# Kernel tuning notes

Hardware: AMD Instinct MI355X
Metric: run time of the kernel (lower is better)

Reference implementation:

```python
import math
import jax, jax.numpy as jnp
from jax import lax
import numpy as np

D_MODEL = 2048
BATCH = 4
SEQ = 2048
DEPTH = 2

MIX_W = 1024
CONV_W = 3
CONV_CH = MIX_W
S5_CH = MIX_W
S5_GROUP = 16
S5_GROUPS = S5_CH // S5_GROUP
S5_STATE = 64
SB_HEADS = 8
SB_BLOCK = 128
GLA_HEADS = 4
GLA_DK = MIX_W // 2 // GLA_HEADS
GLA_DV = MIX_W // GLA_HEADS
GLA_RANK = 16
GLA_TAU = 16.0
GLA_CHUNK = 16
D_FF = ((-(-8 * D_MODEL // 3)) + 255) // 256 * 256
DEEPNORM_ALPHA = (2.0 * DEPTH) ** 0.25
DEEPNORM_BETA = (8.0 * DEPTH) ** -0.25
IN_SPLITS = (CONV_CH, CONV_CH, CONV_CH,
             S5_CH,
             MIX_W, MIX_W, MIX_W,
             GLA_HEADS * GLA_DK, GLA_HEADS * GLA_DK,
             GLA_HEADS * GLA_DV, GLA_HEADS * GLA_DV,
             GLA_RANK,
             D_MODEL, D_MODEL, D_MODEL, D_MODEL)
IN_WIDTH = sum(IN_SPLITS)


def _layer_norm(x, eps=1e-5):
    x32 = x.astype(jnp.float32)
    mu = jnp.mean(x32, axis=-1, keepdims=True)
    var = jnp.mean(jnp.square(x32 - mu), axis=-1, keepdims=True)
    return ((x32 - mu) * lax.rsqrt(var + eps)).astype(x.dtype)


def _short_conv(b_gate, c_gate, x_in, conv_w):
    h = c_gate * x_in
    y = lax.conv_general_dilated(h, conv_w[:, None, :].astype(h.dtype), (1,), [(CONV_W - 1, 0)],
                                 dimension_numbers=('NWC', 'WIO', 'NWC'),
                                 feature_group_count=h.shape[-1])
    return b_gate * y


def _s5(u, lam_re, lam_im, b_re, b_im, c_re, c_im, d_skip, log_dt):
    f32 = jnp.float32
    bsz, seq, _ = u.shape
    u32 = u.astype(f32)
    ug = u32.reshape(bsz, seq, S5_GROUPS, S5_GROUP)
    lr, li = lam_re.astype(f32), lam_im.astype(f32)
    dt = jnp.exp(log_dt.astype(f32))[:, None]
    mag = jnp.exp(lr * dt)
    ang = li * dt
    ab_re, ab_im = mag * jnp.cos(ang), mag * jnp.sin(ang)
    den = lr * lr + li * li
    nr, ni = ab_re - 1.0, ab_im
    f_re = (nr * lr + ni * li) / den
    f_im = (ni * lr - nr * li) / den
    br, bi = b_re.astype(f32), b_im.astype(f32)
    bb_re = f_re[..., None] * br - f_im[..., None] * bi
    bb_im = f_re[..., None] * bi + f_im[..., None] * br
    xr = jnp.einsum('blgh,gph->blgp', ug, bb_re)
    xi = jnp.einsum('blgh,gph->blgp', ug, bb_im)
    a_re = jnp.broadcast_to(ab_re, xr.shape)
    a_im = jnp.broadcast_to(ab_im, xr.shape)

    def combine(e1, e2):
        a1r, a1i, b1r, b1i = e1
        a2r, a2i, b2r, b2i = e2
        return (a1r * a2r - a1i * a2i,
                a1r * a2i + a1i * a2r,
                a2r * b1r - a2i * b1i + b2r,
                a2r * b1i + a2i * b1r + b2i)

    _, _, sr, si = lax.associative_scan(combine, (a_re, a_im, xr, xi), axis=1)
    y = (jnp.einsum('blgp,ghp->blgh', sr, c_re.astype(f32))
         - jnp.einsum('blgp,ghp->blgh', si, c_im.astype(f32)))
    y = y.reshape(bsz, seq, S5_CH) + d_skip.astype(f32) * u32
    return y.astype(u.dtype)


def _stick_breaking(q, k, v):
    bsz, seq, nh, dh = q.shape
    q = q * dh ** -0.5
    outs = []
    for i in range(seq // SB_BLOCK):
        t0 = i * SB_BLOCK
        kv_len = t0 + SB_BLOCK
        q_blk = q[:, t0:kv_len]
        k_blk, v_blk = k[:, :kv_len], v[:, :kv_len]
        z = jnp.einsum('bthd,bshd->bhts', q_blk, k_blk).astype(jnp.float32)
        t_pos = t0 + jnp.arange(SB_BLOCK)[:, None]
        s_pos = jnp.arange(kv_len)[None, :]
        mask = s_pos < t_pos
        log_beta = jax.nn.log_sigmoid(z)
        log_1m = jnp.where(mask, jax.nn.log_sigmoid(-z), 0.0)
        tail = lax.cumsum(log_1m, axis=3, reverse=True) - log_1m
        w = jnp.where(mask, jnp.exp(log_beta + tail), 0.0)
        outs.append(jnp.einsum('bhts,bshd->bthd', w.astype(v.dtype), v_blk))
    return jnp.concatenate(outs, axis=1)


def _gla_chunked(q, k, v, log_a):
    f32 = jnp.float32
    bsz, seq, nh, dk = q.shape
    dv = v.shape[-1]
    n = seq // GLA_CHUNK

    def chunks(t):
        return t.astype(f32).reshape(bsz, n, GLA_CHUNK, nh, t.shape[-1]).transpose(0, 3, 1, 2, 4)

    qc = chunks(q) * dk ** -0.5
    kc, vc, la = chunks(k), chunks(v), chunks(log_a)
    b = jnp.cumsum(la, axis=3)
    causal = jnp.tril(jnp.ones((GLA_CHUNK, GLA_CHUNK), bool))
    diff = b[:, :, :, :, None, :] - b[:, :, :, None, :, :]
    decay = jnp.exp(jnp.where(causal[:, :, None], diff, -jnp.inf))
    scores = jnp.einsum('bhntk,bhnsk,bhntsk->bhnts', qc, kc, decay)
    o_intra = jnp.einsum('bhnts,bhnsv->bhntv', scores, vc)
    b_end = b[:, :, :, -1:, :]
    q_dec = qc * jnp.exp(b)
    k_dec = kc * jnp.exp(b_end - b)
    a_end = jnp.exp(b_end[:, :, :, 0, :])

    def step(state, inp):
        q_n, k_n, v_n, a_n = inp
        o_n = jnp.einsum('bhtk,bhkv->bhtv', q_n, state)
        state = a_n[..., None] * state + jnp.einsum('bhsk,bhsv->bhkv', k_n, v_n)
        return state, o_n

    xs = (jnp.moveaxis(q_dec, 2, 0), jnp.moveaxis(k_dec, 2, 0),
          jnp.moveaxis(vc, 2, 0), jnp.moveaxis(a_end, 2, 0))
    s0 = jnp.zeros((bsz, nh, dk, dv), f32)
    _, o_inter = lax.scan(step, s0, xs)
    o = o_intra + jnp.moveaxis(o_inter, 0, 2)
    return o.transpose(0, 2, 3, 1, 4).reshape(bsz, seq, nh, dv).astype(q.dtype)


def _hybrid_mixer(h, w_in, conv_w, w_conv_out, lam_re, lam_im, b_re, b_im, c_re, c_im, d_skip,
                  log_dt, w_s5_val, w_s5_gate, w_sb_out, gla_w_gate, gla_b_gate, gla_norm_g,
                  w_gla_out, w_o):
    bsz, seq, _ = h.shape
    proj = h @ w_in
    split_at = np.cumsum(IN_SPLITS)[:-1].tolist()
    (cv_b, cv_c, cv_x, s5_u, sb_q, sb_k, sb_v, gl_q, gl_k, gl_v, gl_r, gl_lr,
     g_conv, g_s5, g_sb, g_gla) = jnp.split(proj, split_at, axis=-1)

    def heads(t, nh):
        return t.reshape(bsz, seq, nh, -1)

    y_conv = _short_conv(cv_b, cv_c, cv_x, conv_w) @ w_conv_out
    s = jax.nn.gelu(_s5(s5_u, lam_re, lam_im, b_re, b_im, c_re, c_im, d_skip, log_dt))
    y_s5 = (s @ w_s5_val) * jax.nn.sigmoid(s @ w_s5_gate)
    o_sb = _stick_breaking(heads(sb_q, SB_HEADS), heads(sb_k, SB_HEADS), heads(sb_v, SB_HEADS))
    y_sb = o_sb.reshape(bsz, seq, MIX_W) @ w_sb_out
    log_a = jax.nn.log_sigmoid((gl_lr @ gla_w_gate + gla_b_gate).astype(jnp.float32)) / GLA_TAU
    o_gla = _gla_chunked(heads(gl_q, GLA_HEADS), heads(gl_k, GLA_HEADS), heads(gl_v, GLA_HEADS),
                         log_a.reshape(bsz, seq, GLA_HEADS, GLA_DK))
    o_gla = _layer_norm(o_gla) * gla_norm_g.reshape(GLA_HEADS, GLA_DV)
    y_gla = (o_gla.reshape(bsz, seq, MIX_W) * jax.nn.silu(gl_r)) @ w_gla_out
    merged = (jax.nn.sigmoid(g_conv) * y_conv + jax.nn.sigmoid(g_s5) * y_s5
              + jax.nn.sigmoid(g_sb) * y_sb + jax.nn.sigmoid(g_gla) * y_gla)
    return merged @ w_o


def setup_inputs(seed: int = 0) -> dict:
    key = jax.random.key(seed)
    ks = jax.random.split(key, 32)
    f32 = jnp.float32

    def nrm(i, shape, scale):
        return jax.random.normal(ks[i], shape, f32) * scale

    L, D = DEPTH, D_MODEL
    G, P, H = S5_GROUPS, S5_STATE, S5_GROUP
    return {
        'x': nrm(0, (BATCH, SEQ, D), 1.0),
        'c': nrm(1, (BATCH, D), 1.0),
        'ada_w': nrm(2, (L, D, 6 * D), 0.5 * D ** -0.5),
        'ada_b': nrm(3, (L, 6 * D), 0.02),
        'w_in': nrm(4, (L, D, IN_WIDTH), D ** -0.5),
        'conv_w': nrm(5, (L, CONV_W, CONV_CH), CONV_W ** -0.5),
        'w_conv_out': nrm(6, (L, CONV_CH, D), CONV_CH ** -0.5),
        's5_lam_re': -0.5 + nrm(7, (L, G, P), 0.01),
        's5_lam_im': jnp.pi * jnp.arange(P, dtype=f32) + nrm(8, (L, G, P), 0.01),
        's5_b_re': nrm(9, (L, G, P, H), (2 * H) ** -0.5),
        's5_b_im': nrm(10, (L, G, P, H), (2 * H) ** -0.5),
        's5_c_re': nrm(11, (L, G, H, P), P ** -0.5),
        's5_c_im': nrm(12, (L, G, H, P), P ** -0.5),
        's5_d': nrm(13, (L, S5_CH), 1.0),
        's5_log_dt': jax.random.uniform(ks[14], (L, G), f32, math.log(1e-3), math.log(1e-1)),
        'w_s5_val': nrm(15, (L, S5_CH, D), S5_CH ** -0.5),
        'w_s5_gate': nrm(16, (L, S5_CH, D), S5_CH ** -0.5),
        'w_sb_out': nrm(17, (L, MIX_W, D), MIX_W ** -0.5),
        'gla_w_gate': nrm(18, (L, GLA_RANK, GLA_HEADS * GLA_DK), GLA_RANK ** -0.5),
        'gla_b_gate': nrm(19, (L, GLA_HEADS * GLA_DK), 0.1),
        'gla_norm_g': 1.0 + nrm(20, (L, GLA_HEADS * GLA_DV), 0.02),
        'w_gla_out': nrm(21, (L, MIX_W, D), MIX_W ** -0.5),
        'w_o': nrm(22, (L, D, D), DEEPNORM_BETA * D ** -0.5),
        'ln1_g': 1.0 + nrm(23, (L, D), 0.02),
        'ln1_b': nrm(24, (L, D), 0.02),
        'ffn_w_gate': nrm(25, (L, D, D_FF), D ** -0.5),
        'ffn_w_up': nrm(26, (L, D, D_FF), D ** -0.5),
        'ffn_w_down': nrm(27, (L, D_FF, D), DEEPNORM_BETA * D_FF ** -0.5),
        'ln2_g': 1.0 + nrm(28, (L, D), 0.02),
        'ln2_b': nrm(29, (L, D), 0.02),
    }


def reference(x, c, ada_w, ada_b, w_in, conv_w, w_conv_out, s5_lam_re, s5_lam_im, s5_b_re, s5_b_im,
              s5_c_re, s5_c_im, s5_d, s5_log_dt, w_s5_val, w_s5_gate, w_sb_out, gla_w_gate,
              gla_b_gate, gla_norm_g, w_gla_out, w_o, ln1_g, ln1_b, ffn_w_gate, ffn_w_up,
              ffn_w_down, ln2_g, ln2_b):
    for l in range(DEPTH):
        mod = jax.nn.silu(c) @ ada_w[l] + ada_b[l]
        sh1, sc1, gt1, sh2, sc2, gt2 = [m[:, None, :] for m in jnp.split(mod, 6, axis=-1)]
        h = _layer_norm(x) * (1.0 + sc1) + sh1
        mix = _hybrid_mixer(h, w_in[l], conv_w[l], w_conv_out[l], s5_lam_re[l], s5_lam_im[l],
                            s5_b_re[l], s5_b_im[l], s5_c_re[l], s5_c_im[l], s5_d[l], s5_log_dt[l],
                            w_s5_val[l], w_s5_gate[l], w_sb_out[l], gla_w_gate[l], gla_b_gate[l],
                            gla_norm_g[l], w_gla_out[l], w_o[l])
        x = _layer_norm(DEEPNORM_ALPHA * x + gt1 * mix) * ln1_g[l] + ln1_b[l]
        h = _layer_norm(x) * (1.0 + sc2) + sh2
        ff = (jax.nn.silu(h @ ffn_w_gate[l]) * (h @ ffn_w_up[l])) @ ffn_w_down[l]
        x = _layer_norm(DEEPNORM_ALPHA * x + gt2 * ff) * ln2_g[l] + ln2_b[l]
    return x
```

## Files before the change

### kernel.hip

```cpp
#include <hip/hip_runtime.h>
#include <hip/hip_cooperative_groups.h>
#include <cstdio>
#include <cstdint>
namespace cg = cooperative_groups;

#define LAS __attribute__((address_space(3)))
typedef unsigned short bf16_t;
typedef short bf16x8 __attribute__((ext_vector_type(8)));
typedef short s16x4 __attribute__((ext_vector_type(4)));
typedef float f32x4 __attribute__((ext_vector_type(4)));
typedef unsigned u32x4 __attribute__((ext_vector_type(4)));
typedef unsigned u32x2 __attribute__((ext_vector_type(2)));

constexpr int DM = 2048, NB = 4, SEQ = 2048, MTOK = NB * SEQ, NPROJ = 18688, NIN = 18448, DFF = 5632, NGU = 2 * DFF;
constexpr int C_CVB = 0, C_CVC = 1024, C_CVX = 2048, C_S5U = 3072, C_SBQ = 4096, C_SBK = 5120, C_SBV = 6144, C_GLQ = 7168,
              C_GLK = 7680, C_GLV = 8192, C_GLR = 9216, C_GCONV = 10240, C_GS5 = 12288, C_GSB = 14336, C_GGLA = 16384, C_GLLR = 18432;
constexpr int BR_CONV = 0, BR_S5 = 1024, BR_SB = 2048, BR_GLA = 3072, NBR = 4096;
constexpr float ALPHA = 1.41421356237f;
constexpr float QSCALE = 0.08838834764831845f;

constexpr size_t MiB = 1u << 20;
constexpr size_t W_LAYER = 167 * MiB;
constexpr size_t WO_WIN = 0, WO_WBR = 73 * MiB, WO_WO = 93 * MiB, WO_WGU = 101 * MiB, WO_WD = 145 * MiB;
constexpr size_t WS_W = 0;
// ... 439 lines not shown
__device__ __forceinline__ void s5c_item(const bf16_t* P, const bf16_t* MROW, const bf16_t* SPREV, const float* dsk, bf16_t* BR, int wi, int lane) {
    const int g = wi >> 5, ct = wi & 31, c16 = lane & 15, q = lane >> 4;
    const int cc = ct * 16 + c16, b = cc >> 7, c = cc & 127;
    bf16x8 bf[12];
#pragma unroll
    for (int ks = 0; ks < 8; ++ks) bf[ks] = *(const bf16x8*)(P + (size_t)(b * SEQ + c * 16 + 2 * ks + (q >> 1)) * NPROJ + C_S5U + g * 16 + (q & 1) * 8);
    const bf16_t* sp = SPREV + ((size_t)(b * 128 + c) * 64 + g) * 128;
#pragma unroll
    for (int ks = 0; ks < 4; ++ks) bf[8 + ks] = *(const bf16x8*)(sp + 32 * ks + 8 * q);
    const bf16_t* Mg = MROW + (size_t)g * 256 * 384;
    const f32x4 dv = *(const f32x4*)(dsk + g * 16 + 4 * q);
#pragma unroll
    for (int i = 0; i < 16; ++i) { f32x4 acc = {0.f, 0.f, 0.f, 0.f};
        const bf16_t* mrow = Mg + (size_t)(16 * i + c16) * 384 + 8 * q;
#pragma unroll
        for (int ks = 0; ks < 8; ++ks) if (ks <= (i >> 1)) { const bf16x8 af = *(const bf16x8*)(mrow + 32 * ks); acc = MFMA16(af, bf[ks], acc); }
#pragma unroll
        for (int ks = 8; ks < 12; ++ks) { const bf16x8 af = *(const bf16x8*)(mrow + 32 * ks); acc = MFMA16(af, bf[ks], acc); }
        const size_t m = (size_t)b * SEQ + c * 16 + i;
        const u32x2 uw = *(const u32x2*)(P + m * NPROJ + C_S5U + g * 16 + 4 * q);
        const float y0 = acc[0] + dv[0] * lo16(uw.x), y1 = acc[1] + dv[1] * hi16(uw.x), y2 = acc[2] + dv[2] * lo16(uw.y), y3 = acc[3] + dv[3] * hi16(uw.y);
        u32x2 o; o.x = pk2(gelu_tanh(y0), gelu_tanh(y1)); o.y = pk2(gelu_tanh(y2), gelu_tanh(y3));
        *(u32x2*)(BR + m * NBR + BR_S5 + g * 16 + 4 * q) = o; }
}

__device__ __forceinline__ void stage_vt64(const bf16_t* P, size_t m0, int vcol0, bf16_t* VT, int tid) {
#pragma unroll
    for (int i = 0; i < 4; ++i) { const int id = tid + 512 * i, t = id >> 5, v8 = (id & 31) * 8;
        const u32x4 vv = *(const u32x4*)(P + (m0 + t) * NPROJ + vcol0 + v8);
        VT[(v8 + 0) * 72 + t] = (bf16_t)(vv.x & 0xffffu); VT[(v8 + 1) * 72 + t] = (bf16_t)(vv.x >> 16);
        VT[(v8 + 2) * 72 + t] = (bf16_t)(vv.y & 0xffffu); VT[(v8 + 3) * 72 + t] = (bf16_t)(vv.y >> 16);
        VT[(v8 + 4) * 72 + t] = (bf16_t)(vv.z & 0xffffu); VT[(v8 + 5) * 72 + t] = (bf16_t)(vv.z >> 16);
        VT[(v8 + 6) * 72 + t] = (bf16_t)(vv.w & 0xffffu); VT[(v8 + 7) * 72 + t] = (bf16_t)(vv.w >> 16); }
}

__device__ __forceinline__ void glaa_item(const bf16_t* P, const float* wgate, const float* bgate, float* BCUM, float* AEND, float* LCT, unsigned char* smem, int it, int tid) {
    const int bh = it >> 5, cn = it & 31, b = bh >> 2, h = bh & 3; const size_t m0 = (size_t)b * SEQ + cn * 64;
    const int lane = tid & 63, w = tid >> 6, c16 = lane & 15, q = lane >> 4;
    float* lrs = (float*)smem;
    float* part = (float*)(smem + 4096);
    bf16_t* KdT = (bf16_t*)(smem + 8192);
    bf16_t* VT = (bf16_t*)(smem + 8192 + 18432);
    if (tid < 128) { const int t = tid >> 1, hf = tid & 1; const u32x4 v = *(const u32x4*)(P + (m0 + t) * NPROJ + C_GLLR + hf * 8);
        float* d = lrs + t * 16 + hf * 8; d[0] = lo16(v.x); d[1] = hi16(v.x); d[2] = lo16(v.y); d[3] = hi16(v.y); d[4] = lo16(v.z); d[5] = hi16(v.z); d[6] = lo16(v.w); d[7] = hi16(v.w); }
    stage_vt64(P, m0, C_GLV + h * 256, VT, tid);
    __syncthreads();
    const int k = tid & 127, tg = tid >> 7;
    float wg[16];
#pragma unroll
    for (int r = 0; r < 16; ++r) wg[r] = wgate[r * 512 + h * 128 + k];
    const float bias = bgate[h * 128 + k];
    float bl[16]; float run = 0.f;
#pragma unroll
    for (int tt = 0; tt < 16; ++tt) { const float* lr = lrs + (16 * tg + tt) * 16; float z = bias;
#pragma unroll
        for (int r = 0; r < 16; ++r) z += lr[r] * wg[r];
        const float la = (fminf(z, 0.f) - __logf(1.f + __expf(-fabsf(z)))) * (1.f / 16.f);
        run += la; bl[tt] = run; }
    part[tg * 128 + k] = run;
    __syncthreads();
    float off = 0.f, bend = 0.f;
#pragma unroll
    for (int g2 = 0; g2 < 4; ++g2) { const float pv = part[g2 * 128 + k]; bend += pv; if (g2 < tg) off += pv; }
    if (tg == 0) AEND[(size_t)(bh * 32 + cn) * 128 + k] = __expf(bend);
    unsigned kd[8];
#pragma unroll
    for (int tt = 0; tt < 16; tt += 2) {
        const float b0 = bl[tt] + off, b1 = bl[tt + 1] + off; const size_t t0 = m0 + 16 * tg + tt;
        BCUM[t0 * 512 + h * 128 + k] = b0; BCUM[(t0 + 1) * 512 + h * 128 + k] = b1;
        const float k0v = bf2f(P[t0 * NPROJ + C_GLK + h * 128 + k]), k1v = bf2f(P[(t0 + 1) * NPROJ + C_GLK + h * 128 + k]);
        kd[tt >> 1] = pk2(k0v * __expf(bend - b0), k1v * __expf(bend - b1)); }
    { u32x4 w0, w1; w0.x = kd[0]; w0.y = kd[1]; w0.z = kd[2]; w0.w = kd[3]; w1.x = kd[4]; w1.y = kd[5]; w1.z = kd[6]; w1.w = kd[7];
      *(u32x4*)(KdT + k * 72 + 16 * tg) = w0; *(u32x4*)(KdT + k * 72 + 16 * tg + 8) = w1; }
    __syncthreads();
    float* out = LCT + (size_t)(bh * 32 + cn) * 32768;
#pragma unroll
    for (int vi = 0; vi < 2; ++vi) { const int vt = 2 * w + vi;
        const bf16x8 a0 = *(const bf16x8*)(VT + (16 * vt + c16) * 72 + 8 * q), a1 = *(const bf16x8*)(VT + (16 * vt + c16) * 72 + 32 + 8 * q);
#pragma unroll
        for (int kt = 0; kt < 8; ++kt) { f32x4 acc = {0.f, 0.f, 0.f, 0.f};
            const bf16x8 b0 = *(const bf16x8*)(KdT + (16 * kt + c16) * 72 + 8 * q), b1 = *(const bf16x8*)(KdT + (16 * kt + c16) * 72 + 32 + 8 * q);
            acc = MFMA16(a0, b0, acc); acc = MFMA16(a1, b1, acc);
#pragma unroll
            for (int j = 0; j < 4; ++j) out[(size_t)(16 * vt + 4 * q + j) * 128 + 16 * kt + c16] = acc[j]; } }
    __syncthreads();
}

__device__ __forceinline__ void glac_item(const bf16_t* P, const float* BCUM, const bf16_t* SNT, const float* gn, bf16_t* BR, unsigned char* smem, int it, int tid) {
    const int bh = it >> 5, cn = it & 31, b = bh >> 2, h = bh & 3; const size_t m0 = (size_t)b * SEQ + cn * 64;
    const int lane = tid & 63, w = tid >> 6, c16 = lane & 15, q = lane >> 4;
    bf16_t* Qd = (bf16_t*)smem;
    bf16_t* Ki = (bf16_t*)(smem + 17408);
    bf16_t* Pm = (bf16_t*)(smem + 34816);
    bf16_t* VT = (bf16_t*)(smem + 44032);
    float* st = (float*)(smem + 44032 + 36864);
    stage_vt64(P, m0, C_GLV + h * 256, VT, tid);
    { const int k = tid & 127, tg = tid >> 7;
#pragma unroll 4
      for (int tt = 0; tt < 16; ++tt) { const int t = 16 * tg + tt; const size_t m = m0 + t;
          const float bv = BCUM[m * 512 + h * 128 + k];
          const float qv = bf2f(P[m * NPROJ + C_GLQ + h * 128 + k]), kv = bf2f(P[m * NPROJ + C_GLK + h * 128 + k]);
          Qd[t * 136 + k] = (bf16_t)f2bf(qv * QSCALE * __expf(bv)); Ki[t * 136 + k] = (bf16_t)f2bf(kv * __expf(-bv)); } }
    __syncthreads();
#pragma unroll
    for (int ti = 0; ti < 2; ++ti) { const int tile = 2 * w + ti, tt = tile >> 2, stl = tile & 3; f32x4 acc = {0.f, 0.f, 0.f, 0.f};
        if (stl <= tt) {
#pragma unroll
            for (int ks = 0; ks < 4; ++ks) { const bf16x8 af = *(const bf16x8*)(Qd + (16 * tt + c16) * 136 + 32 * ks + 8 * q), bfr = *(const bf16x8*)(Ki + (16 * stl + c16) * 136 + 32 * ks + 8 * q);
                acc = MFMA16(af, bfr, acc); } }
#pragma unroll
        for (int j = 0; j < 4; ++j) { const int t = 16 * tt + 4 * q + j, s = 16 * stl + c16; Pm[t * 72 + s] = (bf16_t)f2bf((s <= t) ? acc[j] : 0.f); } }
    __syncthreads();
    {
        const int tt = w & 3, vt0 = 8 * (w >> 2);
        bf16x8 pa[2], qa[4];
#pragma unroll
        for (int ks = 0; ks < 2; ++ks) pa[ks] = *(const bf16x8*)(Pm + (16 * tt + c16) * 72 + 32 * ks + 8 * q);
#pragma unroll
        for (int ks = 0; ks < 4; ++ks) qa[ks] = *(const bf16x8*)(Qd + (16 * tt + c16) * 136 + 32 * ks + 8 * q);
        const bf16_t* Sg = SNT + (size_t)(bh * 32 + cn) * 32768;
        f32x4 o[8];
#pragma unroll
        for (int vi = 0; vi < 8; ++vi) { const int vt = vt0 + vi; f32x4 acc = {0.f, 0.f, 0.f, 0.f};
#pragma unroll
            for (int ks = 0; ks < 2; ++ks) { const bf16x8 bfr = *(const bf16x8*)(VT + (16 * vt + c16) * 72 + 32 * ks + 8 * q); acc = MFMA16(pa[ks], bfr, acc); }
#pragma unroll
            for (int ks = 0; ks < 4; ++ks) { const bf16x8 bfr = *(const bf16x8*)(Sg + (size_t)(16 * vt + c16) * 128 + 32 * ks + 8 * q); acc = MFMA16(qa[ks], bfr, acc); }
            o[vi] = acc; }
        float s1[4], s2[4];
#pragma unroll
        for (int j = 0; j < 4; ++j) { float a1 = 0.f, a2 = 0.f;
#pragma unroll
            for (int vi = 0; vi < 8; ++vi) { a1 += o[vi][j]; a2 += o[vi][j] * o[vi][j]; }
#pragma unroll
            for (int x = 1; x < 16; x <<= 1) { a1 += __shfl_xor(a1, x); a2 += __shfl_xor(a2, x); }
            s1[j] = a1; s2[j] = a2; }
        if (c16 == 0) {
#pragma unroll
            for (int j = 0; j < 4; ++j) { st[((w >> 2) * 64 + 16 * tt + 4 * q + j) * 2] = s1[j]; st[((w >> 2) * 64 + 16 * tt + 4 * q + j) * 2 + 1] = s2[j]; } }
        __syncthreads();
#pragma unroll
        for (int j = 0; j < 4; ++j) { const int t = 16 * tt + 4 * q + j;
            const float a1 = st[t * 2] + st[(64 + t) * 2], a2 = st[t * 2 + 1] + st[(64 + t) * 2 + 1];
            const float mean = a1 * (1.f / 256.f), var = a2 * (1.f / 256.f) - mean * mean, rstd = rsqrtf(var + 1e-5f);
            const size_t m = m0 + t;
#pragma unroll
            for (int vi = 0; vi < 8; ++vi) { const int v = 16 * (vt0 + vi) + c16;
                const float r = bf2f(P[m * NPROJ + C_GLR + h * 256 + v]);
                BR[m * NBR + BR_GLA + h * 256 + v] = (bf16_t)f2bf((o[vi][j] - mean) * rstd * gn[h * 256 + v] * siluf_(r)); } }
    }
    __syncthreads();
}

__device__ __forceinline__ void attn_unit(const bf16_t* P, bf16_t* BR, unsigned char* smem, int unit, int tid) {
    const int lane = tid & 63, w = tid >> 6, c16 = lane & 15, q = lane >> 4;
    bf16_t* Ks = (bf16_t*)smem;
    bf16_t* VT = (bf16_t*)(smem + 8704);
    const int bh = unit >> 3, pr = unit & 7, b = bh >> 3, h = bh & 7;
    for (int half = 0; half < 2; ++half) {
        const int qb = half ? 15 - pr : pr;
        const int tq = qb * 128 + 16 * w + c16;
        const size_t mq = (size_t)b * SEQ + tq;
        bf16x8 qf[4];
#pragma unroll
        for (int ks = 0; ks < 4; ++ks) qf[ks] = *(const bf16x8*)(P + mq * NPROJ + C_SBQ + h * 128 + 32 * ks + 8 * q);
        f32x4 o[8];
#pragma unroll
        for (int d = 0; d < 8; ++d) o[d] = (f32x4){0.f, 0.f, 0.f, 0.f};
        float R = 0.f;
        for (int kt = qb * 4 + 3; kt >= 0; --kt) {
            const int key0 = kt * 32;
            __syncthreads();
            { const int key = tid >> 4, d8 = (tid & 15) * 8; const size_t mk = (size_t)b * SEQ + key0 + key;
              const u32x4 kv = *(const u32x4*)(P + mk * NPROJ + C_SBK + h * 128 + d8);
              const u32x4 vv = *(const u32x4*)(P + mk * NPROJ + C_SBV + h * 128 + d8);
              *(u32x4*)(Ks + key * 136 + d8) = kv;
              VT[(d8 + 0) * 40 + key] = (bf16_t)(vv.x & 0xffffu); VT[(d8 + 1) * 40 + key] = (bf16_t)(vv.x >> 16);
              VT[(d8 + 2) * 40 + key] = (bf16_t)(vv.y & 0xffffu); VT[(d8 + 3) * 40 + key] = (bf16_t)(vv.y >> 16);
              VT[(d8 + 4) * 40 + key] = (bf16_t)(vv.z & 0xffffu); VT[(d8 + 5) * 40 + key] = (bf16_t)(vv.z >> 16);
              VT[(d8 + 6) * 40 + key] = (bf16_t)(vv.w & 0xffffu); VT[(d8 + 7) * 40 + key] = (bf16_t)(vv.w >> 16); }
            __syncthreads();
            if (key0 > qb * 128 + 16 * w + 15) continue;
            f32x4 s0 = {0.f, 0.f, 0.f, 0.f}, s1 = {0.f, 0.f, 0.f, 0.f};
#pragma unroll
            for (int ks = 0; ks < 4; ++ks) { const bf16x8 a0 = *(const bf16x8*)(Ks + c16 * 136 + 32 * ks + 8 * q), a1 = *(const bf16x8*)(Ks + (16 + c16) * 136 + 32 * ks + 8 * q);
                s0 = MFMA16(a0, qf[ks], s0); s1 = MFMA16(a1, qf[ks], s1); }
            float z0[4], z1[4], c0[4], c1[4]; bool v0[4], v1[4];
#pragma unroll
            for (int j = 0; j < 4; ++j) { const int sp = key0 + 4 * q + j; z0[j] = s0[j] * QSCALE; z1[j] = s1[j] * QSCALE; v0[j] = sp < tq; v1[j] = (sp + 16) < tq;
                c0[j] = v0[j] ? softplusf_(z0[j]) : 0.f; c1[j] = v1[j] ? softplusf_(z1[j]) : 0.f; }
            c0[2] += c0[3]; c0[1] += c0[2]; c0[0] += c0[1]; c1[2] += c1[3]; c1[1] += c1[2]; c1[0] += c1[1];
            const float T0 = c0[0], T1 = c1[0];
            const float a0x = __shfl_xor(T0, 16), b0x = T0 + a0x, cc0 = __shfl_xor(b0x, 32);
            const float a1x = __shfl_xor(T1, 16), b1x = T1 + a1x, cc1 = __shfl_xor(b1x, 32);
            const float after0 = ((q & 1) ? 0.f : a0x) + ((q & 2) ? 0.f : cc0), after1 = ((q & 1) ? 0.f : a1x) + ((q & 2) ? 0.f : cc1);
            const float all0 = b0x + cc0, all1 = b1x + cc1;
            const float base1 = R + after1, base0 = R + all1 + after0;
            float w0[4], w1[4];
#pragma unroll
            for (int j = 0; j < 4; ++j) { w0[j] = v0[j] ? __expf(z0[j] - (c0[j] + base0)) : 0.f; w1[j] = v1[j] ? __expf(z1[j] - (c1[j] + base1)) : 0.f; }
            R += all0 + all1;
            union { bf16x8 v; unsigned u[4]; } wf;
            wf.u[0] = pk2(w0[0], w0[1]); wf.u[1] = pk2(w0[2], w0[3]); wf.u[2] = pk2(w1[0], w1[1]); wf.u[3] = pk2(w1[2], w1[3]);
#pragma unroll
            for (int dt = 0; dt < 8; ++dt) { const int d = 16 * dt + c16;
                union { bf16x8 v; s16x4 hlf[2]; } af;
                af.hlf[0] = *(const s16x4*)(VT + d * 40 + 4 * q); af.hlf[1] = *(const s16x4*)(VT + d * 40 + 16 + 4 * q);
                o[dt] = MFMA16(af.v, wf.v, o[dt]); }
        }
#pragma unroll
        for (int dt = 0; dt < 8; ++dt) { u32x2 ov; ov.x = pk2(o[dt][0], o[dt][1]); ov.y = pk2(o[dt][2], o[dt][3]);
            *(u32x2*)(BR + mq * NBR + BR_SB + h * 128 + 16 * dt + 4 * q) = ov; }
    }
    __syncthreads();
}


#define XB_TMO      128
#define XB_XCNT(j)  (256  + 64 * (j))
#define XB_XSUB(j)  (1280 + 64 * (j))
#define XB_XGEN(j)  (2304 + 64 * (j))
#define XB_TOP      3328
#define XB_TOPGEN   3392
#define XCD_BAR_WORDS 3456
#define XB_SPIN_CAP (1u << 22)
__device__ __forceinline__ unsigned xb_ld(unsigned* p)              { return __hip_atomic_load(p, __ATOMIC_RELAXED, __HIP_MEMORY_SCOPE_AGENT); }
__device__ __forceinline__ unsigned xb_add(unsigned* p, unsigned v) { return __hip_atomic_fetch_add(p, v, __ATOMIC_RELAXED, __HIP_MEMORY_SCOPE_AGENT); }
__device__ __forceinline__ unsigned xb_xcc_id() { return (unsigned)__builtin_amdgcn_s_getreg((3 << 11) | 20) & 0xFu; }
#define XB_SPIN(cond, bar) do { unsigned _sp = 0; while (cond) { __builtin_amdgcn_s_sleep(1); \
    if ((++_sp & 255u) == 0u) { if (xb_ld(&(bar)[XB_TMO])) break; if (_sp > XB_SPIN_CAP) { atomicAdd(&(bar)[XB_TMO], 1u); break; } } } } while (0)
struct XcdBarrier { unsigned* bar; unsigned x; volatile LAS unsigned* st; };
__device__ __forceinline__ XcdBarrier xcd_barrier_post(unsigned* bar, volatile LAS unsigned* st) {
    XcdBarrier b; b.bar = bar; b.x = xb_xcc_id(); b.st = st;
    if (threadIdx.x == 0) (void)xb_add(&bar[XB_XCNT(b.x)], 1u);
    return b;
}
__device__ __forceinline__ void xcd_barrier_complete(unsigned* bar, unsigned x, unsigned& nloc, unsigned& nx) {
    const unsigned G = gridDim.x * gridDim.y * gridDim.z;
    unsigned sum, cnt, mine, sp = 0u;
    for (;;) {
        sum = 0u; cnt = 0u; mine = 0u;
#pragma unroll
        for (unsigned j = 0; j < 16; ++j) { const unsigned c = xb_ld(&bar[XB_XCNT(j)]); sum += c; cnt += (c > 0u) ? 1u : 0u; mine = (j == x) ? c : mine; }
        if (sum == G) break;
        __builtin_amdgcn_s_sleep(1);
        if ((++sp & 255u) == 0u) { if (xb_ld(&bar[XB_TMO])) break; if (sp > XB_SPIN_CAP) { atomicAdd(&bar[XB_TMO], 1u); break; } }
    }
    nloc = mine > 0u ? mine : 1u; nx = cnt > 0u ? cnt : 1u;
}
__device__ __forceinline__ void xcd_barrier(const XcdBarrier& b) {
    asm volatile("s_waitcnt vmcnt(0)" ::: "memory");
    __syncthreads();
    if (threadIdx.x == 0) {
        unsigned* bar = b.bar;
        __builtin_amdgcn_s_waitcnt(0);
        unsigned nloc = b.st[0], nx = b.st[1];
        if (nloc == 0u) { xcd_barrier_complete(bar, b.x, nloc, nx); b.st[0] = nloc; b.st[1] = nx; }
        const unsigned old = xb_add(&bar[XB_XSUB(b.x)], 1u);
        const unsigned gen = old / nloc;
        if (old + 1u == (gen + 1u) * nloc) {
            __builtin_amdgcn_fence(__ATOMIC_RELEASE, "agent");
            asm volatile("s_waitcnt vmcnt(0)" ::: "memory");
            const unsigned og = xb_add(&bar[XB_TOP], 1u);
            const unsigned tg = og / nx;
            if (og + 1u == (tg + 1u) * nx) xb_add(&bar[XB_TOPGEN], 1u);
            else XB_SPIN(xb_ld(&bar[XB_TOPGEN]) == tg, bar);
            __builtin_amdgcn_fence(__ATOMIC_ACQUIRE, "agent");
            xb_add(&bar[XB_XGEN(b.x)], 1u);
            asm volatile("s_waitcnt vmcnt(0)" ::: "memory");
        } else {
            XB_SPIN(xb_ld(&bar[XB_XGEN(b.x)]) == gen, bar);
            __builtin_amdgcn_fence(__ATOMIC_ACQUIRE, "agent");
            asm volatile("s_waitcnt vmcnt(0)" ::: "memory");
        }
    }
    __syncthreads();
}

constexpr int NPH = 23;
__global__ void __launch_bounds__(512, 2) mk_fwd(Args a) {
    extern __shared__ __attribute__((aligned(16))) unsigned char smem[];
    cg::grid_group grid = cg::this_grid();
    int tid = threadIdx.x, lane = tid & 63, wave = __builtin_amdgcn_readfirstlane(tid >> 6);
    int G = gridDim.x, bid = blockIdx.x, gw = bid * 8 + wave, ngw = G * 8;
    LAS unsigned char* lds = (LAS unsigned char*)smem;
    unsigned char* ws = a.ws;
    float* MOD = (float*)(ws + WS_MOD);
    bf16_t* H = (bf16_t*)(ws + WS_H); bf16_t* PROJ = (bf16_t*)(ws + WS_PROJ); bf16_t* ACT = (bf16_t*)(ws + WS_ACT);
    bf16_t* BR = (bf16_t*)(ws + WS_BR); float* Y = (float*)(ws + WS_Y); bf16_t* MBF = (bf16_t*)(ws + WS_MB); float* X1 = (float*)(ws + WS_X1);
    float* SLOC = (float*)(ws + WS_SLOC); bf16_t* SPREV = (bf16_t*)(ws + WS_SPREV); float* BCUM = (float*)(ws + WS_BCUM);
    float* AEND = (float*)(ws + WS_AEND); float* LCT = (float*)(ws + WS_LCT); bf16_t* SNT = (bf16_t*)(ws + WS_SNT);
    const int lo = a.ph_lo, hi = a.ph_hi;
    volatile LAS unsigned* xst = (volatile LAS unsigned*)(lds + LDS_BYTES - 64);
    if (tid == 0) { xst[0] = 0u; xst[1] = 0u; }
    __syncthreads();
    XcdBarrier xbar = xcd_barrier_post((unsigned*)(ws + WS_CTL), xst);
#define IN(k) (lo <= (k) && (k) < hi)
#define SEAM(k) do { if (IN(k) && IN((k) + 1)) { if ((k) == 0) grid.sync(); else xcd_barrier(xbar); } FRESH(); } while (0)
#define FRESH() do { tid = threadIdx.x; asm volatile("" : "+v"(tid)); lane = tid & 63; wave = __builtin_amdgcn_readfirstlane(tid >> 6); bid = blockIdx.x; asm volatile("" : "+s"(bid)); G = gridDim.x; asm volatile("" : "+s"(G)); gw = bid * 8 + wave; ngw = G * 8; } while (0)

    if (IN(0)) {
        {
            float* sc = (float*)smem;
            for (int i = tid; i < NB * DM; i += 512) sc[i] = siluf_(a.in[I_C][i]);
            __syncthreads();
            for (int it = bid; it < 384; it += G) p0_adaln_item(a, smem, it, tid);
            __syncthreads();
        }
        for (int it = bid; it < 128; it += G) p0_s5pre_item(a, smem, it, tid);
        __syncthreads();
        p0_transposes(a, smem, gw, ngw, wave, lane);
        __syncthreads();
    }
    SEAM(0);

    for (int l = 0; l < 2; ++l) {
        const int pb = 1 + 11 * l;
        const unsigned char* wl = ws + WS_W + (size_t)l * W_LAYER;
        const unsigned char* s5w = ws + WS_S5M + (size_t)l * S5_LAYER;
        const float* modl = MOD + (size_t)l * 4 * 12288;
        const float* xin = l == 0 ? a.in[I_X] : a.out;
        if (IN(pb + 0) && l == 0) ln_phase(xin, nullptr, nullptr, nullptr, modl + 2048, modl, H, gw, ngw, lane);
        if (l == 0) SEAM(pb + 0);
        if (IN(pb + 1)) { pg8::Gemm g{H, (const bf16_t*)(wl + WO_WIN), DM, DM, DM}; pg8::StaticOrder S; S.init(MTOK, NPROJ, G, bid);
            pg8::EpiBf16 E{PROJ, NPROJ}; pg8::gemm_phase(lds, g, S, E, tid); }
        SEAM(pb + 1);
        if (IN(pb + 2)) {
            for (int u = bid; u < 256; u += G) attn_unit(PROJ, BR, smem, u, tid);
            for (int it = bid; it < 512; it += G) glaa_item(PROJ, a.in[I_GLAWG] + (size_t)l * 16 * 512, a.in[I_GLABG] + l * 512, BCUM, AEND, LCT, smem, it, tid);
            for (int it = gw; it < 2048; it += ngw) s5a_item(PROJ, (const bf16_t*)(s5w + S5O_MIN), SLOC, it, lane);
            for (int it = bid; it < 2048; it += G) conv_item(PROJ, BR, a.in[I_CONVW] + (size_t)l * 3 * 1024, it, tid);
        }
        SEAM(pb + 2);
        if (IN(pb + 3)) {
            for (int it = bid; it < 32 + 1024; it += G) {
                if (it < 32) { const int idx = it * 512 + tid, b = idx >> 12, g = (idx >> 6) & 63, p = idx & 63;
                    const float2 ab = ((const float2*)(s5w + S5O_A16))[g * 64 + p]; float sr = 0.f, si = 0.f;
#pragma unroll 4
                    for (int c = 0; c < 128; ++c) { const size_t base = ((size_t)(b * 128 + c) * 64 + g) * 128;
                        SPREV[base + p] = (bf16_t)f2bf(sr); SPREV[base + 64 + p] = (bf16_t)f2bf(si);
                        const float lr = SLOC[base + p], li = SLOC[base + 64 + p];
                        const float nr = ab.x * sr - ab.y * si + lr, ni = ab.x * si + ab.y * sr + li; sr = nr; si = ni; } }
                else { const int idx = (it - 32) * 512 + tid, bh = idx >> 15, e = idx & 32767, k = e & 127; float s = 0.f;
#pragma unroll 4
                    for (int cn = 0; cn < 32; ++cn) { const size_t base = (size_t)(bh * 32 + cn);
                        SNT[base * 32768 + e] = (bf16_t)f2bf(s);
                        s = AEND[base * 128 + k] * s + LCT[base * 32768 + e]; } }
            }
        }
        SEAM(pb + 3);
        if (IN(pb + 4)) {
            for (int it = bid; it < 512; it += G) glac_item(PROJ, BCUM, SNT, a.in[I_GLANG] + l * 1024, BR, smem, it, tid);
            for (int it = gw; it < 2048; it += ngw) s5c_item(PROJ, (const bf16_t*)(s5w + S5O_MROW), SPREV, a.in[I_S5D] + l * 1024, BR, it, lane);
        }
        SEAM(pb + 4);
        if (IN(pb + 5)) { pg8::Gemm g{BR, (const bf16_t*)(wl + WO_WBR), NBR, 1024, 1024}; pg8::BranchOrder S{G, bid};
            pg8::EpiBranch E{PROJ, Y, MBF}; pg8::gemm_phase(lds, g, S, E, tid); }
        SEAM(pb + 5);
        if (IN(pb + 6)) { pg8::Gemm g{MBF, (const bf16_t*)(wl + WO_WO), DM, DM, DM}; pg8::StaticOrder S; S.init(MTOK, DM, G, bid);
            pg8::EpiResid E{xin, modl + 2 * 2048, Y}; pg8::gemm_phase(lds, g, S, E, tid); }
        SEAM(pb + 6);
        if (IN(pb + 7)) ln_phase(Y, a.in[I_LN1G] + l * DM, a.in[I_LN1B] + l * DM, X1, modl + 4 * 2048, modl + 3 * 2048, H, gw, ngw, lane);
        SEAM(pb + 7);
        if (IN(pb + 8)) { pg8::Gemm g{H, (const bf16_t*)(wl + WO_WGU), DM, DM, DM}; pg8::StaticOrder S; S.init(MTOK, NGU, G, bid);
            pg8::EpiGateUp E{ACT}; pg8::gemm_phase(lds, g, S, E, tid); }
        SEAM(pb + 8);
        if (IN(pb + 9)) { pg8::Gemm g{ACT, (const bf16_t*)(wl + WO_WD), DFF, DFF, DFF}; pg8::StaticOrder S; S.init(MTOK, DM, G, bid);
            pg8::EpiResid E{X1, modl + 5 * 2048, Y}; pg8::gemm_phase(lds, g, S, E, tid); }
        SEAM(pb + 9);
        if (IN(pb + 10)) { const float* modn = MOD + (size_t)(l + 1) * 4 * 12288;
            ln_phase(Y, a.in[I_LN2G] + l * DM, a.in[I_LN2B] + l * DM, a.out, l == 0 ? modn + 2048 : nullptr, l == 0 ? modn : nullptr, H, gw, ngw, lane); }
        if (l == 0) SEAM(pb + 10);
    }
#undef IN
#undef SEAM
}

#ifndef MK_SPLIT
#define MK_SPLIT 0
#endif
extern "C" void kernel_launch(void* const* d_in, const int* in_sizes, int n_in, void* d_out, int out_size, void* d_ws, size_t ws_size, hipStream_t stream) {
    static int grid = 0;
    if (grid == 0) {
        if (n_in != 30 || ws_size < WS_END) { fprintf(stderr, "kernel_launch: unexpected n_in %d or ws_size %zu (< %zu)\n", n_in, ws_size, (size_t)WS_END); grid = -1; return; }
        int dev = 0, cus = 0, per_cu = 0;
        hipGetDevice(&dev); hipDeviceGetAttribute(&cus, hipDeviceAttributeMultiprocessorCount, dev);
        if (hipFuncSetAttribute((const void*)mk_fwd, hipFuncAttributeMaxDynamicSharedMemorySize, LDS_BYTES) != hipSuccess) { fprintf(stderr, "kernel_launch: hipFuncSetAttribute failed\n"); grid = -1; return; }
        if (hipOccupancyMaxActiveBlocksPerMultiprocessor(&per_cu, (const void*)mk_fwd, 512, LDS_BYTES) != hipSuccess || per_cu < 1) { fprintf(stderr, "kernel_launch: occupancy query says %d\n", per_cu); per_cu = 1; }
        (void)hipGetLastError();
        grid = cus > 256 ? 256 : cus;
    }
    if (grid < 0) return;
    if (hipMemsetAsync((char*)d_ws + WS_CTL, 0, CTL_BYTES, stream) != hipSuccess) { fprintf(stderr, "memset failed\n"); return; }
    Args a{};
    for (int i = 0; i < 30; ++i) a.in[i] = (const float*)d_in[i];
    a.out = (float*)d_out; a.ws = (unsigned char*)d_ws;
#if MK_SPLIT
    for (int ph = 0; ph < NPH; ++ph) { a.ph_lo = ph; a.ph_hi = ph + 1; hipLaunchKernelGGL(mk_fwd, dim3(grid), dim3(512), LDS_BYTES, stream, a); }
#else
    a.ph_lo = 0; a.ph_hi = NPH;
    void* args[] = {&a};
    hipError_t e = hipLaunchCooperativeKernel((const void*)mk_fwd, dim3(grid), dim3(512), args, LDS_BYTES, stream);
    if (e != hipSuccess) fprintf(stderr, "cooperative launch failed: %s (grid %d)\n", hipGetErrorString(e), grid);
#endif
}
```

Baseline: 4.400 ms.

## Double-buffer stick-breaking attention K/V tiles with 64-key blocks and swizzled V

Restructures the stick-breaking attention loop to process 64 keys per iteration instead of 32, using double-buffered LDS tiles with register prefetch of the next K/V block so there is one barrier per iteration instead of two. The V transpose is XOR-swizzled to reduce LDS bank conflicts, and softplus/exp switch to exp2/log2 intrinsics. Masking is applied only on diagonal tiles via a templated helper. Also adds compile-time phase-repetition macros for profiling, which are inactive by default. The larger LDS footprint and register use could lower occupancy, and skipping max-subtraction in the softplus is a numerical risk.

```diff
diff --git a/kernel.hip b/kernel.hip
--- a/kernel.hip
+++ b/kernel.hip
@@ -615,11 +615,44 @@
     __syncthreads();
 }
 
+template <bool MASKED>
+__device__ __forceinline__ void sb_weights(const f32x4 (&s)[4], int key0, int tq, int q, float& R, bf16x8& wA, bf16x8& wB) {
+    constexpr float SC2 = QSCALE * 1.4426950408889634f;
+    float z[4][4], c[4][4];
+#pragma unroll
+    for (int sb = 0; sb < 4; ++sb)
+#pragma unroll
+        for (int j = 0; j < 4; ++j) { z[sb][j] = s[sb][j] * SC2; const float sp = __builtin_amdgcn_logf(1.f + __builtin_amdgcn_exp2f(z[sb][j]));
+            c[sb][j] = (!MASKED || (key0 + 16 * sb + 4 * q + j) < tq) ? sp : 0.f; }
+    float aft[4], all[4];
+#pragma unroll
+    for (int sb = 0; sb < 4; ++sb) { c[sb][2] += c[sb][3]; c[sb][1] += c[sb][2]; c[sb][0] += c[sb][1];
+        const float T = c[sb][0], ax = __shfl_xor(T, 16), bx = T + ax, cx = __shfl_xor(bx, 32);
+        aft[sb] = ((q & 1) ? 0.f : ax) + ((q & 2) ? 0.f : cx); all[sb] = bx + cx; }
+    float base[4];
+    base[3] = R + aft[3]; base[2] = R + all[3] + aft[2]; base[1] = R + all[3] + all[2] + aft[1]; base[0] = R + all[3] + all[2] + all[1] + aft[0];
+    R += (all[0] + all[1]) + (all[2] + all[3]);
+    float wv[4][4];
+#pragma unroll
+    for (int sb = 0; sb < 4; ++sb)
+#pragma unroll
+        for (int j = 0; j < 4; ++j) { const float e = __builtin_amdgcn_exp2f(z[sb][j] - (c[sb][j] + base[sb]));
+            wv[sb][j] = (!MASKED || (key0 + 16 * sb + 4 * q + j) < tq) ? e : 0.f; }
+    union { bf16x8 v; unsigned u[4]; } a, b;
+    a.u[0] = pk2(wv[0][0], wv[0][1]); a.u[1] = pk2(wv[0][2], wv[0][3]); a.u[2] = pk2(wv[1][0], wv[1][1]); a.u[3] = pk2(wv[1][2], wv[1][3]);
+    b.u[0] = pk2(wv[2][0], wv[2][1]); b.u[1] = pk2(wv[2][2], wv[2][3]); b.u[2] = pk2(wv[3][0], wv[3][1]); b.u[3] = pk2(wv[3][2], wv[3][3]);
+    wA = a.v; wB = b.v;
+}
+
 __device__ __forceinline__ void attn_unit(const bf16_t* P, bf16_t* BR, unsigned char* smem, int unit, int tid) {
     const int lane = tid & 63, w = tid >> 6, c16 = lane & 15, q = lane >> 4;
-    bf16_t* Ks = (bf16_t*)smem;
-    bf16_t* VT = (bf16_t*)(smem + 8704);
+    bf16_t* KsB = (bf16_t*)smem;
+    bf16_t* VTB = (bf16_t*)(smem + 34816);
     const int bh = unit >> 3, pr = unit & 7, b = bh >> 3, h = bh & 7;
+    const int lkey = tid >> 4, ld8 = (tid & 15) * 8;
+    const int keyA = lkey ^ (4 * (tid & 15)), keyB = keyA ^ 32;
+    const bf16_t* Kg = P + (size_t)b * SEQ * NPROJ + C_SBK + h * 128 + ld8;
+    const bf16_t* Vg = P + (size_t)b * SEQ * NPROJ + C_SBV + h * 128 + ld8;
     for (int half = 0; half < 2; ++half) {
         const int qb = half ? 15 - pr : pr;
         const int tq = qb * 128 + 16 * w + c16;
@@ -631,45 +664,42 @@
 #pragma unroll
         for (int d = 0; d < 8; ++d) o[d] = (f32x4){0.f, 0.f, 0.f, 0.f};
         float R = 0.f;
-        for (int kt = qb * 4 + 3; kt >= 0; --kt) {
-            const int key0 = kt * 32;
+        const int nt = 2 * qb + 2;
+        u32x4 pk0, pk1, pv0, pv1;
+        { const size_t r0 = (size_t)((nt - 1) * 64 + lkey) * NPROJ, r1 = r0 + (size_t)32 * NPROJ;
+          pk0 = *(const u32x4*)(Kg + r0); pk1 = *(const u32x4*)(Kg + r1); pv0 = *(const u32x4*)(Vg + r0); pv1 = *(const u32x4*)(Vg + r1); }
+        for (int it = 0; it < nt; ++it) {
+            const int kt = nt - 1 - it, key0 = kt * 64;
+            bf16_t* Ks = KsB + (it & 1) * 8704; bf16_t* VT = VTB + (it & 1) * 9216;
+            *(u32x4*)(Ks + lkey * 136 + ld8) = pk0; *(u32x4*)(Ks + (32 + lkey) * 136 + ld8) = pk1;
+            { bf16_t* vd = VT + ld8 * 72 + keyA;
+              vd[0 * 72] = (bf16_t)(pv0.x & 0xffffu); vd[1 * 72] = (bf16_t)(pv0.x >> 16); vd[2 * 72] = (bf16_t)(pv0.y & 0xffffu); vd[3 * 72] = (bf16_t)(pv0.y >> 16);
+              vd[4 * 72] = (bf16_t)(pv0.z & 0xffffu); vd[5 * 72] = (bf16_t)(pv0.z >> 16); vd[6 * 72] = (bf16_t)(pv0.w & 0xffffu); vd[7 * 72] = (bf16_t)(pv0.w >> 16);
+              vd = VT + ld8 * 72 + keyB;
+              vd[0 * 72] = (bf16_t)(pv1.x & 0xffffu); vd[1 * 72] = (bf16_t)(pv1.x >> 16); vd[2 * 72] = (bf16_t)(pv1.y & 0xffffu); vd[3 * 72] = (bf16_t)(pv1.y >> 16);
+              vd[4 * 72] = (bf16_t)(pv1.z & 0xffffu); vd[5 * 72] = (bf16_t)(pv1.z >> 16); vd[6 * 72] = (bf16_t)(pv1.w & 0xffffu); vd[7 * 72] = (bf16_t)(pv1.w >> 16); }
             __syncthreads();
-            { const int key = tid >> 4, d8 = (tid & 15) * 8; const size_t mk = (size_t)b * SEQ + key0 + key;
-              const u32x4 kv = *(const u32x4*)(P + mk * NPROJ + C_SBK + h * 128 + d8);
-              const u32x4 vv = *(const u32x4*)(P + mk * NPROJ + C_SBV + h * 128 + d8);
-              *(u32x4*)(Ks + key * 136 + d8) = kv;
-              VT[(d8 + 0) * 40 + key] = (bf16_t)(vv.x & 0xffffu); VT[(d8 + 1) * 40 + key] = (bf16_t)(vv.x >> 16);
-              VT[(d8 + 2) * 40 + key] = (bf16_t)(vv.y & 0xffffu); VT[(d8 + 3) * 40 + key] = (bf16_t)(vv.y >> 16);
-              VT[(d8 + 4) * 40 + key] = (bf16_t)(vv.z & 0xffffu); VT[(d8 + 5) * 40 + key] = (bf16_t)(vv.z >> 16);
-              VT[(d8 + 6) * 40 + key] = (bf16_t)(vv.w & 0xffffu); VT[(d8 + 7) * 40 + key] = (bf16_t)(vv.w >> 16); }
-            __syncthreads();
-            if (key0 > qb * 128 + 16 * w + 15) continue;
-            f32x4 s0 = {0.f, 0.f, 0.f, 0.f}, s1 = {0.f, 0.f, 0.f, 0.f};
-#pragma unroll
-            for (int ks = 0; ks < 4; ++ks) { const bf16x8 a0 = *(const bf16x8*)(Ks + c16 * 136 + 32 * ks + 8 * q), a1 = *(const bf16x8*)(Ks + (16 + c16) * 136 + 32 * ks + 8 * q);
-                s0 = MFMA16(a0, qf[ks], s0); s1 = MFMA16(a1, qf[ks], s1); }
-            float z0[4], z1[4], c0[4], c1[4]; bool v0[4], v1[4];
-#pragma unroll
-            for (int j = 0; j < 4; ++j) { const int sp = key0 + 4 * q + j; z0[j] = s0[j] * QSCALE; z1[j] = s1[j] * QSCALE; v0[j] = sp < tq; v1[j] = (sp + 16) < tq;
-                c0[j] = v0[j] ? softplusf_(z0[j]) : 0.f; c1[j] = v1[j] ? softplusf_(z1[j]) : 0.f; }
-            c0[2] += c0[3]; c0[1] += c0[2]; c0[0] += c0[1]; c1[2] += c1[3]; c1[1] += c1[2]; c1[0] += c1[1];
-            const float T0 = c0[0], T1 = c1[0];
-            const float a0x = __shfl_xor(T0, 16), b0x = T0 + a0x, cc0 = __shfl_xor(b0x, 32);
-            const float a1x = __shfl_xor(T1, 16), b1x = T1 + a1x, cc1 = __shfl_xor(b1x, 32);
-            const float after0 = ((q & 1) ? 0.f : a0x) + ((q & 2) ? 0.f : cc0), after1 = ((q & 1) ? 0.f : a1x) + ((q & 2) ? 0.f : cc1);
-            const float all0 = b0x + cc0, all1 = b1x + cc1;
-            const float base1 = R + after1, base0 = R + all1 + after0;
-            float w0[4], w1[4];
-#pragma unroll
-            for (int j = 0; j < 4; ++j) { w0[j] = v0[j] ? __expf(z0[j] - (c0[j] + base0)) : 0.f; w1[j] = v1[j] ? __expf(z1[j] - (c1[j] + base1)) : 0.f; }
-            R += all0 + all1;
-            union { bf16x8 v; unsigned u[4]; } wf;
-            wf.u[0] = pk2(w0[0], w0[1]); wf.u[1] = pk2(w0[2], w0[3]); wf.u[2] = pk2(w1[0], w1[1]); wf.u[3] = pk2(w1[2], w1[3]);
-#pragma unroll
-            for (int dt = 0; dt < 8; ++dt) { const int d = 16 * dt + c16;
-                union { bf16x8 v; s16x4 hlf[2]; } af;
-                af.hlf[0] = *(const s16x4*)(VT + d * 40 + 4 * q); af.hlf[1] = *(const s16x4*)(VT + d * 40 + 16 + 4 * q);
-                o[dt] = MFMA16(af.v, wf.v, o[dt]); }
+            if (it + 1 < nt) { const size_t r0 = (size_t)((kt - 1) * 64 + lkey) * NPROJ, r1 = r0 + (size_t)32 * NPROJ;
+                pk0 = *(const u32x4*)(Kg + r0); pk1 = *(const u32x4*)(Kg + r1); pv0 = *(const u32x4*)(Vg + r0); pv1 = *(const u32x4*)(Vg + r1); }
+            const int tmin = qb * 128 + 16 * w;
+            if (key0 <= tmin + 15) {
+                f32x4 s[4];
+#pragma unroll
+                for (int sb = 0; sb < 4; ++sb) s[sb] = (f32x4){0.f, 0.f, 0.f, 0.f};
+#pragma unroll
+                for (int ks = 0; ks < 4; ++ks)
+#pragma unroll
+                    for (int sb = 0; sb < 4; ++sb) { const bf16x8 af = *(const bf16x8*)(Ks + (16 * sb + c16) * 136 + 32 * ks + 8 * q); s[sb] = MFMA16(af, qf[ks], s[sb]); }
+                bf16x8 wA, wB;
+                if (key0 + 64 <= tmin) sb_weights<false>(s, key0, tq, q, R, wA, wB);
+                else sb_weights<true>(s, key0, tq, q, R, wA, wB);
+#pragma unroll
+                for (int dt = 0; dt < 8; ++dt) { const int m = (2 * dt + (c16 >> 3)) & 15; const bf16_t* vr = VT + (16 * dt + c16) * 72;
+                    union { bf16x8 v; s16x4 hlf[2]; } aA, aB;
+                    aA.hlf[0] = *(const s16x4*)(vr + 4 * (q ^ m)); aA.hlf[1] = *(const s16x4*)(vr + 4 * ((q + 4) ^ m));
+                    aB.hlf[0] = *(const s16x4*)(vr + 4 * ((q + 8) ^ m)); aB.hlf[1] = *(const s16x4*)(vr + 4 * ((q + 12) ^ m));
+                    o[dt] = MFMA16(aA.v, wA, o[dt]); o[dt] = MFMA16(aB.v, wB, o[dt]); }
+            }
         }
 #pragma unroll
         for (int dt = 0; dt < 8; ++dt) { u32x2 ov; ov.x = pk2(o[dt][0], o[dt][1]); ov.y = pk2(o[dt][2], o[dt][3]);
@@ -677,7 +707,6 @@
     }
     __syncthreads();
 }
-
 
 #define XB_TMO      128
 #define XB_XCNT(j)  (256  + 64 * (j))
@@ -759,10 +788,15 @@
     __syncthreads();
     XcdBarrier xbar = xcd_barrier_post((unsigned*)(ws + WS_CTL), xst);
 #define IN(k) (lo <= (k) && (k) < hi)
+#ifndef REPMASK
+#define REPMASK 0u
+#endif
+#define REPS(kind) ((((unsigned)(REPMASK) >> (kind)) & 1u) ? 2 : 1)
+#define PHASE(k, kind) if (IN(k)) for (int rep_ = 0; rep_ < REPS(kind); ++rep_, (rep_ < REPS(kind) ? (xcd_barrier(xbar), 0) : 0))
 #define SEAM(k) do { if (IN(k) && IN((k) + 1)) { if ((k) == 0) grid.sync(); else xcd_barrier(xbar); } FRESH(); } while (0)
 #define FRESH() do { tid = threadIdx.x; asm volatile("" : "+v"(tid)); lane = tid & 63; wave = __builtin_amdgcn_readfirstlane(tid >> 6); bid = blockIdx.x; asm volatile("" : "+s"(bid)); G = gridDim.x; asm volatile("" : "+s"(G)); gw = bid * 8 + wave; ngw = G * 8; } while (0)
 
-    if (IN(0)) {
+    PHASE(0, 0) {
         {
             float* sc = (float*)smem;
             for (int i = tid; i < NB * DM; i += 512) sc[i] = siluf_(a.in[I_C][i]);
@@ -783,19 +817,25 @@
         const unsigned char* s5w = ws + WS_S5M + (size_t)l * S5_LAYER;
         const float* modl = MOD + (size_t)l * 4 * 12288;
         const float* xin = l == 0 ? a.in[I_X] : a.out;
-        if (IN(pb + 0) && l == 0) ln_phase(xin, nullptr, nullptr, nullptr, modl + 2048, modl, H, gw, ngw, lane);
+        PHASE(pb + 0, 1) if (l == 0) ln_phase(xin, nullptr, nullptr, nullptr, modl + 2048, modl, H, gw, ngw, lane);
         if (l == 0) SEAM(pb + 0);
-        if (IN(pb + 1)) { pg8::Gemm g{H, (const bf16_t*)(wl + WO_WIN), DM, DM, DM}; pg8::StaticOrder S; S.init(MTOK, NPROJ, G, bid);
+        PHASE(pb + 1, 2) { pg8::Gemm g{H, (const bf16_t*)(wl + WO_WIN), DM, DM, DM}; pg8::StaticOrder S; S.init(MTOK, NPROJ, G, bid);
             pg8::EpiBf16 E{PROJ, NPROJ}; pg8::gemm_phase(lds, g, S, E, tid); }
         SEAM(pb + 1);
-        if (IN(pb + 2)) {
-            for (int u = bid; u < 256; u += G) attn_unit(PROJ, BR, smem, u, tid);
-            for (int it = bid; it < 512; it += G) glaa_item(PROJ, a.in[I_GLAWG] + (size_t)l * 16 * 512, a.in[I_GLABG] + l * 512, BCUM, AEND, LCT, smem, it, tid);
+        PHASE(pb + 2, 3) {
+#ifndef REP_ATTN
+#define REP_ATTN 1
+#endif
+#ifndef REP_GLAA
+#define REP_GLAA 1
+#endif
+            for (int rr = 0; rr < REP_ATTN; ++rr) for (int u = bid; u < 256; u += G) attn_unit(PROJ, BR, smem, u, tid);
+            for (int rr = 0; rr < REP_GLAA; ++rr) for (int it = bid; it < 512; it += G) glaa_item(PROJ, a.in[I_GLAWG] + (size_t)l * 16 * 512, a.in[I_GLABG] + l * 512, BCUM, AEND, LCT, smem, it, tid);
             for (int it = gw; it < 2048; it += ngw) s5a_item(PROJ, (const bf16_t*)(s5w + S5O_MIN), SLOC, it, lane);
             for (int it = bid; it < 2048; it += G) conv_item(PROJ, BR, a.in[I_CONVW] + (size_t)l * 3 * 1024, it, tid);
         }
         SEAM(pb + 2);
-        if (IN(pb + 3)) {
+        PHASE(pb + 3, 4) {
             for (int it = bid; it < 32 + 1024; it += G) {
                 if (it < 32) { const int idx = it * 512 + tid, b = idx >> 12, g = (idx >> 6) & 63, p = idx & 63;
                     const float2 ab = ((const float2*)(s5w + S5O_A16))[g * 64 + p]; float sr = 0.f, si = 0.f;
@@ -812,26 +852,26 @@
             }
         }
         SEAM(pb + 3);
-        if (IN(pb + 4)) {
+        PHASE(pb + 4, 5) {
             for (int it = bid; it < 512; it += G) glac_item(PROJ, BCUM, SNT, a.in[I_GLANG] + l * 1024, BR, smem, it, tid);
             for (int it = gw; it < 2048; it += ngw) s5c_item(PROJ, (const bf16_t*)(s5w + S5O_MROW), SPREV, a.in[I_S5D] + l * 1024, BR, it, lane);
         }
         SEAM(pb + 4);
-        if (IN(pb + 5)) { pg8::Gemm g{BR, (const bf16_t*)(wl + WO_WBR), NBR, 1024, 1024}; pg8::BranchOrder S{G, bid};
+        PHASE(pb + 5, 6) { pg8::Gemm g{BR, (const bf16_t*)(wl + WO_WBR), NBR, 1024, 1024}; pg8::BranchOrder S{G, bid};
             pg8::EpiBranch E{PROJ, Y, MBF}; pg8::gemm_phase(lds, g, S, E, tid); }
         SEAM(pb + 5);
-        if (IN(pb + 6)) { pg8::Gemm g{MBF, (const bf16_t*)(wl + WO_WO), DM, DM, DM}; pg8::StaticOrder S; S.init(MTOK, DM, G, bid);
+        PHASE(pb + 6, 7) { pg8::Gemm g{MBF, (const bf16_t*)(wl + WO_WO), DM, DM, DM}; pg8::StaticOrder S; S.init(MTOK, DM, G, bid);
             pg8::EpiResid E{xin, modl + 2 * 2048, Y}; pg8::gemm_phase(lds, g, S, E, tid); }
         SEAM(pb + 6);
-        if (IN(pb + 7)) ln_phase(Y, a.in[I_LN1G] + l * DM, a.in[I_LN1B] + l * DM, X1, modl + 4 * 2048, modl + 3 * 2048, H, gw, ngw, lane);
+        PHASE(pb + 7, 8) ln_phase(Y, a.in[I_LN1G] + l * DM, a.in[I_LN1B] + l * DM, X1, modl + 4 * 2048, modl + 3 * 2048, H, gw, ngw, lane);
         SEAM(pb + 7);
-        if (IN(pb + 8)) { pg8::Gemm g{H, (const bf16_t*)(wl + WO_WGU), DM, DM, DM}; pg8::StaticOrder S; S.init(MTOK, NGU, G, bid);
+        PHASE(pb + 8, 9) { pg8::Gemm g{H, (const bf16_t*)(wl + WO_WGU), DM, DM, DM}; pg8::StaticOrder S; S.init(MTOK, NGU, G, bid);
             pg8::EpiGateUp E{ACT}; pg8::gemm_phase(lds, g, S, E, tid); }
         SEAM(pb + 8);
-        if (IN(pb + 9)) { pg8::Gemm g{ACT, (const bf16_t*)(wl + WO_WD), DFF, DFF, DFF}; pg8::StaticOrder S; S.init(MTOK, DM, G, bid);
+        PHASE(pb + 9, 10) { pg8::Gemm g{ACT, (const bf16_t*)(wl + WO_WD), DFF, DFF, DFF}; pg8::StaticOrder S; S.init(MTOK, DM, G, bid);
             pg8::EpiResid E{X1, modl + 5 * 2048, Y}; pg8::gemm_phase(lds, g, S, E, tid); }
         SEAM(pb + 9);
-        if (IN(pb + 10)) { const float* modn = MOD + (size_t)(l + 1) * 4 * 12288;
+        PHASE(pb + 10, 11) { const float* modn = MOD + (size_t)(l + 1) * 4 * 12288;
             ln_phase(Y, a.in[I_LN2G] + l * DM, a.in[I_LN2B] + l * DM, a.out, l == 0 ? modn + 2048 : nullptr, l == 0 ? modn : nullptr, H, gw, ngw, lane); }
         if (l == 0) SEAM(pb + 10);
     }
```

After: 4.164 ms. 1.06x faster.
